# Optimization experiments

Measured on AMD Instinct MI355X. Metric: run time of the kernel, lower is better.

## Reference

```python
import math, functools
import jax, jax.numpy as jnp
from jax import lax

D_MODEL = 1024
BATCH = 4
SEQ = 4096
DEPTH = 1
DEC_BATCH = 128
DEC_SEQ = 4
PAST_LEN = 2048

A_GROUPS = ((128, 1), (512, 4), (2048, 16))
A_HEADS_PER_GROUP = 4
A_HEADS = 12
A_HEAD_DIM = 128
A_WIDTH = A_HEADS * A_HEAD_DIM
A_OUT = A_HEADS_PER_GROUP * A_HEAD_DIM
A_BLOCK = 128
G_HEADS = 8
G_DK = 128
G_DV = 128
G_QK = G_HEADS * G_DK
G_V = G_HEADS * G_DV
G_CONV_CH = 2 * G_QK + G_V
G_CONV = 4
G_CHUNK = 64
N_BRANCH = 2
D_FF = 2816
NORM_EPS = 1e-6
IN_SIZES = (A_WIDTH, A_WIDTH, A_WIDTH, G_CONV_CH, G_V, G_HEADS, G_HEADS, N_BRANCH * D_MODEL)
IN_WIDTH = 3 * A_WIDTH + G_CONV_CH + G_V + 2 * G_HEADS + N_BRANCH * D_MODEL


def _rms(x, w):
    xf = x.astype(jnp.float32)
    y = xf * lax.rsqrt(jnp.mean(xf * xf, axis=-1, keepdims=True) + NORM_EPS)
    return (y * w.astype(jnp.float32)).astype(x.dtype)


def _swiglu(x, w_gu, w_down):
    gate, up = jnp.split(x @ w_gu, 2, axis=-1)
    return (jax.nn.silu(gate) * up) @ w_down


def _split_cols(u, sizes):
    idx, acc = [], 0
    for s in sizes[:-1]:
        acc += s
        idx.append(acc)
    return jnp.split(u, idx, axis=-1)


def _alibi_slopes():
    return jnp.exp2(-8.0 * jnp.arange(1, A_HEADS + 1, dtype=jnp.float32) / A_HEADS)


def _dilated_prompt(q, k, v, window, dil, slopes):
    B, T, H, E = q.shape
    n = T // dil
    nb = -(-n // A_BLOCK)
    npad = nb * A_BLOCK
    wsub = window // dil

    def to_sub(a):
        a = a.reshape(B, n, dil, H, E).transpose(0, 2, 1, 3, 4)
        return jnp.pad(a, ((0, 0), (0, 0), (A_BLOCK, npad - n), (0, 0), (0, 0)))

    def band(a):
        a = to_sub(a)
        prev = a[:, :, :npad].reshape(B, dil, nb, A_BLOCK, H, E)
        cur = a[:, :, A_BLOCK:].reshape(B, dil, nb, A_BLOCK, H, E)
        return jnp.concatenate([prev, cur], axis=3)

    qs = to_sub(q)[:, :, A_BLOCK:].reshape(B, dil, nb, A_BLOCK, H, E)
    kb, vb = band(k), band(v)
    s = jnp.einsum('brnqhe,brnkhe->brnhqk', qs, kb, preferred_element_type=jnp.float32) * (E ** -0.5)
    qi = jnp.arange(A_BLOCK)[:, None]
    kj = jnp.arange(2 * A_BLOCK)[None, :]
    delta = A_BLOCK + qi - kj
    kpos = jnp.arange(nb)[:, None, None] * A_BLOCK + kj[None] - A_BLOCK
    valid = (delta >= 0) & (delta <= wsub) & (kpos >= 0)
    bias = -slopes.astype(jnp.float32)[:, None, None] * (dil * delta).astype(jnp.float32)
    s = jnp.where(valid[:, None], s + bias, -jnp.inf)
    m = jnp.max(s, axis=-1, keepdims=True)
    p = jnp.exp(s - m)
    den = jnp.sum(p, axis=-1)
    o = jnp.einsum('brnhqk,brnkhe->brnqhe', p, vb.astype(jnp.float32)) / jnp.swapaxes(den, -1, -2)[..., None]
    lse = jnp.swapaxes(m[..., 0] + jnp.log(den), -1, -2)
    o = o.reshape(B, dil, npad, H, E)[:, :, :n].transpose(0, 2, 1, 3, 4).reshape(B, T, H, E)
    lse = lse.reshape(B, dil, npad, H)[:, :, :n].transpose(0, 2, 1, 3).reshape(B, T, H)
    return o, lse


def _dilated_sample(q, k, v, kv_buf, window, dil, slopes):
    Bd, S, H, E = q.shape
    wb = kv_buf.shape[1]
    kc = jnp.concatenate([kv_buf[:, :, 0].astype(k.dtype), k], axis=1)
    vc = jnp.concatenate([kv_buf[:, :, 1].astype(v.dtype), v], axis=1)
    j = jnp.arange(window // dil + 1)
    idx = wb + jnp.arange(S)[:, None] - dil * j[None, :]
    valid = idx >= 0
    idx = jnp.maximum(idx, 0)
    kg = kc[:, idx]
    vg = vc[:, idx]
    s = jnp.einsum('bshe,bsjhe->bhsj', q, kg, preferred_element_type=jnp.float32) * (E ** -0.5)
    s = jnp.where(valid, s - slopes.astype(jnp.float32)[:, None, None] * (dil * j).astype(jnp.float32), -jnp.inf)
    m = jnp.max(s, axis=-1, keepdims=True)
    p = jnp.exp(s - m)
    den = jnp.sum(p, axis=-1)
    o = jnp.einsum('bhsj,bsjhe->bshe', p, vg.astype(jnp.float32)) / jnp.swapaxes(den, 1, 2)[..., None]
    lse = jnp.swapaxes(m[..., 0] + jnp.log(den), 1, 2)
    return o, lse


def _merge_groups(outs, lses, dtype):
    o = jnp.stack(outs, axis=0)
    w = jax.nn.softmax(jnp.stack(lses, axis=0), axis=0)
    o = jnp.sum(w[..., None] * o, axis=0)
    B, T = o.shape[:2]
    return o.reshape(B, T, A_OUT).astype(dtype)


def _group_heads(gi):
    return slice(gi * A_HEADS_PER_GROUP, (gi + 1) * A_HEADS_PER_GROUP)


def _attn_prompt(q, k, v, slopes):
    T = q.shape[1]
    outs, lses, rows = [], [], []
    for gi, (win, dil) in enumerate(A_GROUPS):
        hs = _group_heads(gi)
        kg, vg = k[:, :, hs], v[:, :, hs]
        o, l = _dilated_prompt(q[:, :, hs], kg, vg, win, dil, slopes[hs])
        keep = min(win, T)
        rows.append(jnp.stack([kg[:, T - keep:], vg[:, T - keep:]], axis=2))
        outs.append(o)
        lses.append(l)
    return _merge_groups(outs, lses, q.dtype), rows


def _attn_sample(q, k, v, bufs, slopes):
    outs, lses, rows = [], [], []
    for gi, (win, dil) in enumerate(A_GROUPS):
        hs = _group_heads(gi)
        kg, vg = k[:, :, hs], v[:, :, hs]
        o, l = _dilated_sample(q[:, :, hs], kg, vg, bufs[gi], win, dil, slopes[hs])
        rows.append(jnp.stack([kg, vg], axis=2))
        outs.append(o)
        lses.append(l)
    return _merge_groups(outs, lses, q.dtype), rows


def _short_conv(u, buf, w):
    T = u.shape[1]
    full = jnp.concatenate([buf, u], axis=1)
    y = full[:, :T] * w[0]
    for j in range(1, G_CONV):
        y = y + full[:, j:j + T] * w[j]
    return y, full[:, T:]


def _l2norm(x):
    return x * lax.rsqrt(jnp.sum(x * x, axis=-1, keepdims=True) + NORM_EPS)


def _gated_delta_chunked(q, k, v, g, beta, s0):
    B, T, H, _ = q.shape
    C = min(G_CHUNK, T)
    nc = -(-T // C)
    pad = nc * C - T

    def chunks(a):
        a = jnp.pad(a, ((0, 0), (0, pad)) + ((0, 0),) * (a.ndim - 2))
        a = a.reshape((B, nc, C) + a.shape[2:])
        return jnp.moveaxis(a, (1, 3), (0, 2))

    qc, kc, vc, gc, bc = (chunks(a) for a in (q, k, v, g, beta))
    gc = jnp.cumsum(gc, axis=-1)
    incl = jnp.tril(jnp.ones((C, C), bool))
    strict = jnp.tril(jnp.ones((C, C), bool), -1)
    decay = jnp.exp(jnp.where(incl, gc[..., :, None] - gc[..., None, :], -jnp.inf))
    kb = kc * bc[..., None]
    a_low = jnp.where(strict, jnp.einsum('nbhik,nbhjk->nbhij', kb, kc) * decay, 0.0)
    t_mat = a_low + jnp.eye(C, dtype=a_low.dtype)
    solve = functools.partial(lax.linalg.triangular_solve, left_side=True, lower=True, unit_diagonal=True)
    u = solve(t_mat, vc * bc[..., None])
    w = solve(t_mat, kb * jnp.exp(gc)[..., None])
    qk = jnp.einsum('nbhik,nbhjk->nbhij', qc, kc) * decay
    qg = qc * jnp.exp(gc)[..., None]
    kd = kc * jnp.exp(gc[..., -1:] - gc)[..., None]
    g_end = jnp.exp(gc[..., -1])

    def step(s, xs):
        u_i, w_i, qk_i, qg_i, kd_i, ge_i = xs
        v_new = u_i - jnp.einsum('bhck,bhkv->bhcv', w_i, s)
        o_i = jnp.einsum('bhck,bhkv->bhcv', qg_i, s) + jnp.einsum('bhcj,bhjv->bhcv', qk_i, v_new)
        s = s * ge_i[..., None, None] + jnp.einsum('bhck,bhcv->bhkv', kd_i, v_new)
        return s, o_i

    s_end, o = lax.scan(step, s0, (u, w, qk, qg, kd, g_end))
    o = jnp.transpose(o, (1, 0, 3, 2, 4)).reshape(B, nc * C, H, -1)[:, :T]
    return o, s_end


def _gated_deltanet(qkv, z, b_logit, a_logit, conv_buf, s0, conv_w, a_log, dt_bias, norm_w):
    B, T, _ = qkv.shape
    y, conv_new = _short_conv(qkv, conv_buf.astype(qkv.dtype), conv_w)
    y = jax.nn.silu(y.astype(jnp.float32))
    q, k, v = jnp.split(y, [G_QK, 2 * G_QK], axis=-1)
    q = _l2norm(q.reshape(B, T, G_HEADS, G_DK)) * (G_DK ** -0.5)
    k = _l2norm(k.reshape(B, T, G_HEADS, G_DK))
    v = v.reshape(B, T, G_HEADS, G_DV)
    beta = jax.nn.sigmoid(b_logit.astype(jnp.float32))
    g = -jnp.exp(a_log.astype(jnp.float32)) * jax.nn.softplus(a_logit.astype(jnp.float32) + dt_bias.astype(jnp.float32))
    o, s_new = _gated_delta_chunked(q, k, v, g, beta, s0.astype(jnp.float32))
    o = o * lax.rsqrt(jnp.mean(o * o, axis=-1, keepdims=True) + NORM_EPS) * norm_w.astype(jnp.float32)
    o = o * jax.nn.silu(z.astype(jnp.float32).reshape(B, T, G_HEADS, G_DV))
    return o.reshape(B, T, G_V).astype(qkv.dtype), conv_new, s_new


def _layer(x, attn_a, conv_buf, s0, norm_ffn1, w_ffn1_gu, w_ffn1_down, norm_mix, w_in, conv_w,
           gdn_a_log, gdn_dt_bias, gdn_norm, w_proj_a, w_proj_b, w_out, norm_ffn2, w_ffn2_gu, w_ffn2_down):
    B, T, _ = x.shape
    x = x + 0.5 * _swiglu(_rms(x, norm_ffn1), w_ffn1_gu, w_ffn1_down)
    h = _rms(x, norm_mix)
    qa, ka, va, qkv_b, z_b, b_b, a_b, gate = _split_cols(h @ w_in, IN_SIZES)
    heads = lambda t: t.reshape(B, T, A_HEADS, A_HEAD_DIM)
    o_a, kv_rows = attn_a(heads(qa), heads(ka), heads(va))
    o_b, conv_new, s_new = _gated_deltanet(qkv_b, z_b, b_b, a_b, conv_buf, s0, conv_w,
                                           gdn_a_log, gdn_dt_bias, gdn_norm)
    gt = jax.nn.sigmoid(gate.astype(jnp.float32))
    merged = (gt[..., :D_MODEL] * (o_a @ w_proj_a).astype(jnp.float32)
              + gt[..., D_MODEL:] * (o_b @ w_proj_b).astype(jnp.float32))
    x = x + merged.astype(x.dtype) @ w_out
    x = x + 0.5 * _swiglu(_rms(x, norm_ffn2), w_ffn2_gu, w_ffn2_down)
    return x, kv_rows, conv_new, s_new


def setup_inputs(seed: int = 0) -> dict:
    key = jax.random.key(seed)
    ks = jax.random.split(key, 24)
    f32 = jnp.float32
    nrm = lambda k, shape, scale: jax.random.normal(k, shape, f32) * scale
    gain = lambda k, shape: 1.0 + 0.02 * jax.random.normal(k, shape, f32)
    wins = [min(w, PAST_LEN) for (w, _) in A_GROUPS]
    kv_shape = lambda wb: (DEPTH, DEC_BATCH, wb, 2, A_HEADS_PER_GROUP, A_HEAD_DIM)
    dt = jnp.exp(jax.random.uniform(ks[14], (DEPTH, G_HEADS), f32, math.log(1e-3), math.log(0.1)))
    return {
        'x_prompt': nrm(ks[0], (BATCH, SEQ, D_MODEL), 1.0),
        'x_sample': nrm(ks[1], (DEC_BATCH, DEC_SEQ, D_MODEL), 1.0),
        'cache_kv_w128': nrm(ks[2], kv_shape(wins[0]), 1.0),
        'cache_kv_w512': nrm(ks[3], kv_shape(wins[1]), 1.0),
        'cache_kv_w2048': nrm(ks[4], kv_shape(wins[2]), 1.0),
        'state_conv': nrm(ks[5], (DEPTH, DEC_BATCH, G_CONV - 1, G_CONV_CH), 1.0),
        'state_ssm': nrm(ks[6], (DEPTH, DEC_BATCH, G_HEADS, G_DK, G_DV), 0.1),
# ... rest of the reference not shown
```

## Files before the change

### kernel.hip

```cpp
#include <hip/hip_runtime.h>
#include <cstdio>
#include <cstdint>
#define MK_N_LAUNCHES 1
namespace pg8 {
#define PG8_LAS __attribute__((address_space(3)))
typedef unsigned short bf16_t;
typedef short bf16x8 __attribute__((ext_vector_type(8)));
typedef float f32x4 __attribute__((ext_vector_type(4)));
typedef unsigned u32x4 __attribute__((ext_vector_type(4)));
constexpr int BM = 256, BK = 64, HALF = 128, HTB = HALF * BK * 2  , STAGE_BYTES = 8 * HTB, NXCD = 8, WGM = 8;

__host__ __device__ __forceinline__ int lds_byte(int r, int c) { const int st = (r >> 4) * 2 + (c >> 5), rr = r & 15, cc = c & 31, ob = rr * 64 + cc * 2; return st * 1024 + (ob ^ (((ob >> 9) & 1) << 5)); }
__host__ __device__ __forceinline__ void stage_rc(int b, int& R, int& C) { const int st = b / 1024, sb = b % 1024, swz = sb ^ (((sb >> 9) & 1) << 5); R = (st >> 1) * 16 + swz / 64; C = (st & 1) * 32 + (swz % 64) / 2; }
__host__ __device__ __forceinline__ int perm32(int rho) { const int n = rho >> 4, i = rho & 15; return 8 * (i >> 2) + 4 * n + (i & 3); }

struct Unit { int pm, pn; };
struct Gemm { const bf16_t* A; const bf16_t* Bt; int M, N, K; };
struct StaticOrder {
    int nM, nN, nwg, G, c;
    __host__ __device__ void init(int M, int N, int G_, int c_) { nM = M / BM; nN = N / BM; nwg = nM * nN; G = G_; c = c_; }
    __host__ __device__ bool next(int i, Unit& u) const {
        const long L = (long)i * G + c; if (L >= nwg) return false;
        int wgid = (int)L; { const int q = nwg / NXCD, r = nwg % NXCD, xcd = wgid % NXCD, off = wgid / NXCD; wgid = (xcd < r ? xcd * (q + 1) : r * (q + 1) + (xcd - r) * q) + off; }
        const int nig = WGM * nN, gid = wgid / nig, fm = gid * WGM, gsz = (nM - fm) < WGM ? (nM - fm) : WGM;
// ... 497 lines not shown
        if (r < I_GU) { p0_transpose_item(F.in[IN_W2GU], D, NGU, W2A, F.in[IN_NF2], scr, r, F.lane, MapGU()); continue; } r -= I_GU;
        if (r < I_DN) { p0_transpose_item(F.in[IN_W1D], FF, D, W1B, nullptr, scr, r, F.lane, MapId()); continue; } r -= I_DN;
        if (r < I_DN) { p0_transpose_item(F.in[IN_W2D], FF, D, W2B, nullptr, scr, r, F.lane, MapId()); continue; } r -= I_DN;
        if (r < I_IN) { p0_transpose_item(F.in[IN_WIN], D, NIN, WIN, F.in[IN_NMIX], scr, r, F.lane, MapIn()); continue; } r -= I_IN;
        if (r < I_PA) { p0_transpose_item(F.in[IN_WPA], 512, D, WPA, nullptr, scr, r, F.lane, MapId()); continue; } r -= I_PA;
        if (r < I_DD) { p0_transpose_item(F.in[IN_WPB], D, D, WPB, nullptr, scr, r, F.lane, MapId()); continue; } r -= I_DD;
        p0_transpose_item(F.in[IN_WOUT], D, D, WOUT, nullptr, scr, r, F.lane, MapId());
    }
    { const int gt = F.bx * 512 + F.tid, NT = F.G * 512; GAS v4u* z = (GAS v4u*)(WIN + (size_t)NIN * D);
      for (int i = gt; i < (NINP - NIN) * D / 8; i += NT) z[i] = (v4u){0u, 0u, 0u, 0u}; }
    bf16* XB = (bf16*)(F.ws + WS_XB); float* RSTD1 = (float*)(F.ws + WS_RSTD1);
    for (int m0 = gw; m0 < MT; m0 += 2 * NGW) {
        f32x4 v[2][4]; float s[2];
#pragma unroll
        for (int r = 0; r < 2; ++r) { const int m = m0 + r * NGW; s[r] = 0.f;
            if (m < MT) { const float* xrow = (m < MP) ? F.in[IN_XP] + (size_t)m * D : F.in[IN_XS] + (size_t)(m - MP) * D; const GAS f32x4* xr = (const GAS f32x4*)xrow + F.lane;
#pragma unroll
                for (int j = 0; j < 4; ++j) v[r][j] = xr[64 * j]; } }
#pragma unroll
        for (int r = 0; r < 2; ++r) { const int m = m0 + r * NGW;
            if (m < MT) {
#pragma unroll
                for (int j = 0; j < 4; ++j) s[r] += (v[r][j].x * v[r][j].x + v[r][j].y * v[r][j].y) + (v[r][j].z * v[r][j].z + v[r][j].w * v[r][j].w);
                float t = row_sum16(s[r]); t += __shfl_xor(t, 16); t += __shfl_xor(t, 32);
                GAS v2u* o8 = (GAS v2u*)(XB + (size_t)m * D) + F.lane;
#pragma unroll
                for (int j = 0; j < 4; ++j) { v2u w; w.x = pk2(v[r][j].x, v[r][j].y); w.y = pk2(v[r][j].z, v[r][j].w); o8[64 * j] = w; }
                if (F.lane == 0) RSTD1[m] = rsqrtf(t * (1.0f / D) + EPS); } }
    }
}

__device__ __forceinline__ void final_norm(Frame& F) {
    const int gw = F.bx * NWAVES + F.wave, NGW = F.G * NWAVES;
    const float* ssq = (const float*)(F.ctl + CW_SSQ4); const GAS f32x4* nw = (const GAS f32x4*)F.in[IN_NOUT] + F.lane;
    f32x4 g[4];
#pragma unroll
    for (int j = 0; j < 4; ++j) g[j] = nw[64 * j];
    for (int m = gw; m < MT; m += NGW) {
        const float r = rsqrtf(ssq[m] * (1.0f / D) + EPS);
        GAS f32x4* xr = (GAS f32x4*)(F.out + O_Y + (size_t)m * D) + F.lane;
#pragma unroll
        for (int j = 0; j < 4; ++j) { f32x4 v = xr[64 * j]; xr[64 * j] = v * r * g[j]; }
    }
}

template <int K>
__device__ __forceinline__ void skinny_partial(const bf16* A, const bf16* Bt, int r0, int c0, int w, int lane, LAS unsigned char* part) {
    const int m16 = lane & 15, kg = lane >> 4;
    f32x4 acc[2][4];
#pragma unroll
    for (int i = 0; i < 2; ++i)
#pragma unroll
        for (int j = 0; j < 4; ++j) acc[i][j] = (f32x4){0.f, 0.f, 0.f, 0.f};
    const bf16* ap = A + (size_t)(r0 + m16) * K + w * (K / 8) + 8 * kg; const bf16* bp = Bt + (size_t)(c0 + m16) * K + w * (K / 8) + 8 * kg;
#pragma unroll 4
    for (int kb = 0; kb < K / 256; ++kb) {
        bf16x8 a[2], bq[4];
#pragma unroll
        for (int i = 0; i < 2; ++i) a[i] = *(const GAS bf16x8*)(ap + (size_t)16 * i * K + 32 * kb);
#pragma unroll
        for (int j = 0; j < 4; ++j) bq[j] = *(const GAS bf16x8*)(bp + (size_t)16 * j * K + 32 * kb);
#pragma unroll
        for (int i = 0; i < 2; ++i)
#pragma unroll
            for (int j = 0; j < 4; ++j) acc[i][j] = mfma16(bq[j], a[i], acc[i][j]);
    }
#pragma unroll
    for (int i = 0; i < 2; ++i)
#pragma unroll
        for (int j = 0; j < 4; ++j) *(LAS f32x4*)(part + ((w * 8 + i * 4 + j) * 64 + lane) * 16) = acc[i][j];
}
__device__ __forceinline__ f32x4 skinny_reduce(const LAS unsigned char* part, int w, int lane) {
    f32x4 s = {0.f, 0.f, 0.f, 0.f};
#pragma unroll
    for (int p = 0; p < 8; ++p) s = s + *(const LAS f32x4*)(part + ((p * 8 + w) * 64 + lane) * 16);
    return s;
}
template <int K, int MODE>
__device__ __forceinline__ void skinny_resid(Frame& F, const bf16* A, const bf16* Bt, const float* basef, const bf16* baseb, bf16* outb, float* outf, float* ssq, float scale) {
    const int lane = F.lane, w = F.wave, m16 = lane & 15, kg = lane >> 4, wr = w >> 2, wc = w & 3;
    for (int t = F.bx; t < 256; t += F.G) {
        const int r0 = MP + 32 * (t >> 4), c0 = 64 * (t & 15);
        skinny_partial<K>(A, Bt, r0, c0, w, lane, F.ldv);
        WG_BARRIER();
        const f32x4 acc = skinny_reduce(F.ldv, w, lane);
        const int row = r0 + 16 * wr + m16;
        const size_t off = (size_t)row * D + c0 + 16 * wc + 4 * kg;
        f32x4 b;
        if (MODE == 0) b = *(const GAS f32x4*)(basef + off); else { const v2u p = *(const GAS v2u*)(baseb + off); b = (f32x4){bflo(p.x), bfhi(p.x), bflo(p.y), bfhi(p.y)}; }
        const f32x4 v = b + acc * scale;
        if (MODE == 2) *(GAS f32x4*)(outf + off) = v; else { v2u pk; pk.x = pk2(v[0], v[1]); pk.y = pk2(v[2], v[3]); *(GAS v2u*)(outb + off) = pk; }
        float s = (v[0] * v[0] + v[1] * v[1]) + (v[2] * v[2] + v[3] * v[3]);
        s += __shfl_xor(s, 16); s += __shfl_xor(s, 32);
        if (kg == 0) atomicAdd(ssq + row, s);
        WG_BARRIER();
    }
}
__device__ __forceinline__ void skinny_merge(Frame& F, const bf16* OA, const bf16* WPA, const bf16* OB, const bf16* WPB, const bf16* U, bf16* MG) {
    const int lane = F.lane, w = F.wave, m16 = lane & 15, kg = lane >> 4, wr = w >> 2, wc = w & 3;
    for (int t = F.bx; t < 256; t += F.G) {
        const int r0 = MP + 32 * (t >> 4), c0 = 64 * (t & 15);
        skinny_partial<512>(OA, WPA, r0, c0, w, lane, F.ldv);
        skinny_partial<D>(OB, WPB, r0, c0, w, lane, F.ldv + 65536);
        WG_BARRIER();
        const f32x4 aa = skinny_reduce(F.ldv, w, lane), ab = skinny_reduce(F.ldv + 65536, w, lane);
        const int row = r0 + 16 * wr + m16, col = c0 + 16 * wc + 4 * kg;
        const v2u ga = *(const GAS v2u*)(U + (size_t)row * NINP + U_GATE + col), gb = *(const GAS v2u*)(U + (size_t)row * NINP + U_GATE + D + col);
        v2u o; o.x = pk2(sigm(bflo(ga.x)) * aa[0] + sigm(bflo(gb.x)) * ab[0], sigm(bfhi(ga.x)) * aa[1] + sigm(bfhi(gb.x)) * ab[1]);
        o.y = pk2(sigm(bflo(ga.y)) * aa[2] + sigm(bflo(gb.y)) * ab[2], sigm(bfhi(ga.y)) * aa[3] + sigm(bfhi(gb.y)) * ab[3]);
        *(GAS v2u*)(MG + (size_t)row * D + col) = o;
        WG_BARRIER();
    }
}
__device__ __forceinline__ void skinny_ba(Frame& F, const bf16* X1B, const bf16* WIN, const float* ssq, float* BA) {
    const int lane = F.lane, m16 = lane & 15, kg = lane >> 4;
    for (int t = F.bx * NWAVES + F.wave; t < MT / 16; t += F.G * NWAVES) {
        const int row = 16 * t + m16;
        f32x4 acc = {0.f, 0.f, 0.f, 0.f}; { const bf16* ap = X1B + (size_t)row * D + 8 * kg; const bf16* bp = WIN + (size_t)(U_BA + m16) * D + 8 * kg;
#pragma unroll 16
            for (int kb = 0; kb < D / 32; ++kb) acc = mfma16(*(const GAS bf16x8*)(bp + 32 * kb), *(const GAS bf16x8*)(ap + 32 * kb), acc); }
        *(GAS f32x4*)(BA + (size_t)row * 16 + 4 * kg) = acc * rsqrtf(ssq[row] * (1.0f / D) + EPS);
    }
}

constexpr int GP_QR = 0, GP_KR = 17408, GP_KT = 34816, GP_KBG = 53248, GP_BVT = 71680, GP_GKK = 90112, GP_GQK = 107520, GP_TI = 124928, GP_TAB = 134144;
constexpr int GKP = 68;
__device__ __forceinline__ f32x4 mfma4(float a, float b, f32x4 c) { return __builtin_amdgcn_mfma_f32_16x16x4f32(a, b, c, 0, 0, 0); }
__device__ __forceinline__ f32x4 prod_ll(const LAS float* A, int ra, int ca, const LAS float* B, int rb, int cb, f32x4 c, int m16, int kg) {
    const f32x4 av = *(const LAS f32x4*)(A + (ra + m16) * GKP + ca + 4 * kg);
#pragma unroll
    for (int t = 0; t < 4; ++t) c = mfma4(av[t], B[(rb + 4 * kg + t) * GKP + cb + m16], c);
    return c;
}
__device__ __forceinline__ f32x4 prod_lr(const LAS float* A, int ra, int ca, f32x4 x, f32x4 c, int m16, int kg) {
    const f32x4 av = *(const LAS f32x4*)(A + (ra + m16) * GKP + ca + 4 * kg);
#pragma unroll
    for (int t = 0; t < 4; ++t) c = mfma4(av[t], x[t], c);
    return c;
}
__device__ __forceinline__ float softplusf(float x) { return x > 20.f ? x : log1pf(__expf(x)); }

struct PrepIn { v2u raw[19]; v4u zr0, zr1; f32x4 w0, w1, w2, w3; float bl, al; };
__device__ __forceinline__ void prep_fetch(Frame& F, int b, int h, int n, PrepIn& in) {
    const bf16* U = (const bf16*)(F.ws + WS_U); const float* BA = (const float*)(F.ws + WS_BA);
    const int tid = F.tid, row_base = b * SEQ + 64 * n;
    const int gz_t = tid >> 3, gz_c = (tid & 7) * 16;
    in.zr0 = *(const GAS v4u*)(U + (size_t)(row_base + gz_t) * NINP + U_Z + h * 128 + gz_c); in.zr1 = *(const GAS v4u*)(U + (size_t)(row_base + gz_t) * NINP + U_Z + h * 128 + gz_c + 8);
    const int cv_cq = tid & 31, cv_tq = (tid >> 5) & 3, cv_tensor = tid >> 7, cv_cw = cv_tensor * 1024 + h * 128 + 4 * cv_cq, cv_t0 = 16 * cv_tq;
    if (tid < 384) {
        in.w0 = *(const GAS f32x4*)(F.in[IN_CONVW] + cv_cw); in.w1 = *(const GAS f32x4*)(F.in[IN_CONVW] + 3072 + cv_cw); in.w2 = *(const GAS f32x4*)(F.in[IN_CONVW] + 2 * 3072 + cv_cw); in.w3 = *(const GAS f32x4*)(F.in[IN_CONVW] + 3 * 3072 + cv_cw);
#pragma unroll
        for (int i = 0; i < 19; ++i) { const int tok = 64 * n + cv_t0 - 3 + i; in.raw[i] = (v2u){0u, 0u}; if (tok >= 0) in.raw[i] = *(const GAS v2u*)(U + (size_t)(b * SEQ + tok) * NINP + U_QKVB + cv_cw); }
    }
    if (F.wave == 0) { in.bl = BA[(size_t)(row_base + F.lane) * 16 + h]; in.al = BA[(size_t)(row_base + F.lane) * 16 + 8 + h]; }
}
__device__ __forceinline__ void gdn_prep_unit(Frame& F, int b, int h, int n, PrepIn& in, bool has_next, int nb_, int nh_, int nn_, int abl) {
    LAS unsigned char* L = F.ldv;
    LAS float* TAB = (LAS float*)(L + GP_TAB);
    LAS float* GKK = (LAS float*)(L + GP_GKK);
    LAS float* GQK = (LAS float*)(L + GP_GQK);
    const bf16* U = (const bf16*)(F.ws + WS_U); const float* BA = (const float*)(F.ws + WS_BA);
    const int tid = F.tid, lane = F.lane, wave = F.wave;
    const int uidx = (b * 8 + h) * 64 + n;
    unsigned char* rec = F.ws + WS_REC + (size_t)uidx * REC_BYTES;
    const int row_base = b * SEQ + 64 * n;
    const int gz_t = tid >> 3, gz_c = (tid & 7) * 16;
    const int cv_cq = tid & 31, cv_tq = (tid >> 5) & 3, cv_tensor = tid >> 7, cv_c0 = 4 * cv_cq, cv_t0 = 16 * cv_tq;
    if (wave == 0) {
        const int t = lane; const float bl = in.bl, al = in.al;
        const float beta = sigm(bl); const float g = -__expf(F.in[IN_ALOG][h]) * softplusf(al + F.in[IN_DTB][h]);
        float gc = g;
#pragma unroll
        for (int o = 1; o < 64; o <<= 1) { const float v = __shfl_up(gc, o); if (lane >= o) gc += v; }
        const float gl = __shfl(gc, 63);
        TAB[t] = beta; TAB[64 + t] = gc; TAB[128 + t] = __expf(gc); TAB[192 + t] = __expf(gl - gc);
        if (lane == 0) ((float*)(F.ws + WS_GE))[uidx] = __expf(gl);
    }
    WG_BARRIER();
    if (tid < 384 && !(abl & 1)) {
        const int tensor = cv_tensor, c0 = cv_c0, t0 = cv_t0;
        f32x4 x[19];
#pragma unroll
        for (int i = 0; i < 19; ++i) x[i] = (f32x4){bflo(in.raw[i].x), bfhi(in.raw[i].x), bflo(in.raw[i].y), bfhi(in.raw[i].y)};
        const f32x4 w0 = in.w0, w1 = in.w1, w2 = in.w2, w3 = in.w3;
        unsigned tp[4][8];
#pragma unroll
        for (int i = 0; i < 16; ++i) { f32x4 y = w0 * x[i] + w1 * x[i + 1] + w2 * x[i + 2] + w3 * x[i + 3];
#pragma unroll
            for (int e = 0; e < 4; ++e) y[e] = siluf(y[e]);
            if (tensor == 2) y = y * TAB[t0 + i];
            if (tensor < 2) { v2u pk; pk.x = pk2(y[0], y[1]); pk.y = pk2(y[2], y[3]); *(LAS v2u*)(L + (tensor == 0 ? GP_QR : GP_KR) + (t0 + i) * 272 + 2 * c0) = pk; }
            if (tensor > 0) {
#pragma unroll
                for (int e = 0; e < 4; ++e) { const unsigned bq = f2bf(y[e]); if (i & 1) tp[e][i >> 1] |= bq << 16; else tp[e][i >> 1] = bq; } }
        }
        if (tensor > 0) {
#pragma unroll
            for (int e = 0; e < 4; ++e) { LAS unsigned char* dst = L + (tensor == 1 ? GP_KT : GP_BVT) + (c0 + e) * 144 + 2 * t0;
                *(LAS v4u*)dst = (v4u){tp[e][0], tp[e][1], tp[e][2], tp[e][3]}; *(LAS v4u*)(dst + 16) = (v4u){tp[e][4], tp[e][5], tp[e][6], tp[e][7]}; } }
    }
    WG_BARRIER();
    { const unsigned zi[8] = {in.zr0.x, in.zr0.y, in.zr0.z, in.zr0.w, in.zr1.x, in.zr1.y, in.zr1.z, in.zr1.w}; unsigned zo[8];
#pragma unroll
      for (int i = 0; i < 8; ++i) { const float za = bflo(zi[i]), zb = bfhi(zi[i]); const f32x2 nw2 = *(const GAS f32x2*)(F.in[IN_GNORM] + gz_c + 2 * i);
          zo[i] = pk2(za * sigm(za) * nw2[0], zb * sigm(zb) * nw2[1]); }
      *(GAS v4u*)(rec + 73728 + (gz_t * 128 + gz_c) * 2) = (v4u){zo[0], zo[1], zo[2], zo[3]}; *(GAS v4u*)(rec + 73728 + (gz_t * 128 + gz_c + 8) * 2) = (v4u){zo[4], zo[5], zo[6], zo[7]}; }
    if (has_next) prep_fetch(F, nb_, nh_, nn_, in);
    {
        const int m16 = lane & 15, kg = lane >> 4;
        if (!(abl & 2)) for (int job = wave; job < 24; job += 8) {
            int kind, it, jt;
            if (job < 20) { kind = job >= 10; int j = job % 10; it = 0; while (j > it) { j -= it + 1; ++it; } jt = j; }
            else { kind = 2; it = jt = job - 20; }
            const int abase = (kind == 2 ? GP_QR : GP_KR) + (16 * (kind == 1 ? jt : it) + m16) * 272 + 16 * kg;
            const int bbase = (kind == 0 ? GP_KR : GP_QR) + (16 * (kind == 0 ? jt : it) + m16) * 272 + 16 * kg;
            f32x4 acc = {0.f, 0.f, 0.f, 0.f};
#pragma unroll
            for (int kb = 0; kb < 4; ++kb) { const bf16x8 a = *(const LAS bf16x8*)(L + abase + 64 * kb), bb = *(const LAS bf16x8*)(L + bbase + 64 * kb); acc = mfma16(a, bb, acc); }
            if (kind == 0) {
#pragma unroll
                for (int jj = 0; jj < 4; ++jj) GKK[(16 * it + 4 * kg + jj) * GKP + 16 * jt + m16] = acc[jj];
            } else if (kind == 1) {
                *(LAS f32x4*)(GQK + (16 * it + m16) * 68 + 16 * jt + 4 * kg) = acc;
            } else {
#pragma unroll
                for (int jj = 0; jj < 4; ++jj) if (4 * kg + jj == m16) TAB[576 + 16 * it + m16] = acc[jj];
            }
        }
    }
    WG_BARRIER();
    if (tid < 64) {
        const int t = tid; const float rk = rsqrtf(GKK[t * GKP + t] + EPS), rq = rsqrtf(TAB[576 + t] + EPS) * 0.08838834764831845f;
        TAB[256 + t] = rk; TAB[320 + t] = rq; TAB[384 + t] = rq * TAB[128 + t]; TAB[448 + t] = rk * TAB[192 + t]; TAB[512 + t] = rk * TAB[t] * TAB[128 + t];
    }
    WG_BARRIER();
    if (!(abl & 4)) {
        for (int e = tid; e < 4096; e += 512) { const int i = e >> 6, j = e & 63;
            if (j < i) GKK[i * GKP + j] = TAB[i] * TAB[256 + i] * TAB[256 + j] * GKK[i * GKP + j] * __expf(TAB[64 + i] - TAB[64 + j]); }
        const int m16 = lane & 15, kg = lane >> 4;
        { const int it = wave >> 1, kb2 = wave & 1, i = 16 * it + m16; const float sc = TAB[320 + i], gi = TAB[64 + i];
          float o[8];
#pragma unroll
          for (int hlf = 0; hlf < 2; ++hlf) { const int j0 = 32 * kb2 + 16 * hlf + 4 * kg; const f32x4 g = *(const LAS f32x4*)(GQK + i * 68 + j0);
#pragma unroll
              for (int e = 0; e < 4; ++e) { const int j = j0 + e; o[4 * hlf + e] = (j <= i) ? sc * TAB[256 + j] * g[e] * __expf(gi - TAB[64 + j]) : 0.f; } }
          v4u w; w.x = pk2(o[0], o[1]); w.y = pk2(o[2], o[3]); w.z = pk2(o[4], o[5]); w.w = pk2(o[6], o[7]);
          *(GAS v4u*)(rec + 32768 + wave * 1024 + lane * 16) = w; }
#pragma unroll
        for (int r = 0; r < 2; ++r) { const int f = wave * 2 + r, mt = f >> 1, kb2 = f & 1, dk = 16 * mt + m16; float o[8];
#pragma unroll
            for (int hlf = 0; hlf < 2; ++hlf) { const int t0 = 32 * kb2 + 16 * hlf + 4 * kg; const v2u kk = *(const LAS v2u*)(L + GP_KT + dk * 144 + 2 * t0);
                o[4 * hlf + 0] = bflo(kk.x) * TAB[448 + t0]; o[4 * hlf + 1] = bfhi(kk.x) * TAB[448 + t0 + 1]; o[4 * hlf + 2] = bflo(kk.y) * TAB[448 + t0 + 2]; o[4 * hlf + 3] = bfhi(kk.y) * TAB[448 + t0 + 3]; }
            v4u w; w.x = pk2(o[0], o[1]); w.y = pk2(o[2], o[3]); w.z = pk2(o[4], o[5]); w.w = pk2(o[6], o[7]);
            *(GAS v4u*)(rec + 40960 + f * 1024 + lane * 16) = w; }
#pragma unroll
        for (int r = 0; r < 2; ++r) { const int f = wave * 2 + r, mtq = f >> 2, kb = f & 3, t = 16 * mtq + m16; const float sc = TAB[384 + t]; float o[8];
#pragma unroll
            for (int hlf = 0; hlf < 2; ++hlf) { const int d0 = 32 * kb + 16 * hlf + 4 * kg; const v2u qq = *(const LAS v2u*)(L + GP_QR + t * 272 + 2 * d0);
                o[4 * hlf + 0] = bflo(qq.x) * sc; o[4 * hlf + 1] = bfhi(qq.x) * sc; o[4 * hlf + 2] = bflo(qq.y) * sc; o[4 * hlf + 3] = bfhi(qq.y) * sc; }
            v4u w; w.x = pk2(o[0], o[1]); w.y = pk2(o[2], o[3]); w.z = pk2(o[4], o[5]); w.w = pk2(o[6], o[7]);
            *(GAS v4u*)(rec + ((4 + mtq) * 4 + kb) * 1024 + lane * 16) = w; }
        { const int dk = tid >> 2, t0 = (tid & 3) * 16; const v4u a = *(const LAS v4u*)(L + GP_KT + dk * 144 + 2 * t0), bq = *(const LAS v4u*)(L + GP_KT + dk * 144 + 2 * t0 + 16);
          const unsigned wi[8] = {a.x, a.y, a.z, a.w, bq.x, bq.y, bq.z, bq.w}; unsigned wo[8];
#pragma unroll
          for (int i = 0; i < 8; ++i) wo[i] = pk2(bflo(wi[i]) * TAB[512 + t0 + 2 * i], bfhi(wi[i]) * TAB[512 + t0 + 2 * i + 1]);
          *(LAS v4u*)(L + GP_KBG + dk * 144 + 2 * t0) = (v4u){wo[0], wo[1], wo[2], wo[3]}; *(LAS v4u*)(L + GP_KBG + dk * 144 + 2 * t0 + 16) = (v4u){wo[4], wo[5], wo[6], wo[7]}; }
    }
    WG_BARRIER();
    LAS float* TIF = GQK;
    if (!(abl & 8)) {
        const int m16 = lane & 15, kg = lane >> 4;
        if (wave == 0) {
            const LAS float* Ab = GKK + (16 * kg) * GKP + 16 * kg; float r[16];
#pragma unroll
            for (int i = 0; i < 16; ++i) { int lo_ = m16; asm volatile("" : "+v"(lo_)); float a = (lo_ == i) ? 1.f : 0.f;
#pragma unroll
                for (int j4 = 0; j4 < (i + 3) / 4; ++j4) { const f32x4 av = *(const LAS f32x4*)(Ab + i * GKP + 4 * j4);
#pragma unroll
                    for (int e = 0; e < 4; ++e) { const int j = 4 * j4 + e; if (j < i) a -= av[e] * r[j]; } }
                r[i] = a; }
#pragma unroll
            for (int i = 0; i < 16; ++i) TIF[(16 * kg + i) * GKP + 16 * kg + m16] = r[i];
        }
        WG_BARRIER();
        const f32x4 z4 = {0.f, 0.f, 0.f, 0.f};
        if (wave < 3) { const int i = wave + 1, j = wave;
            f32x4 X = prod_ll(GKK, 16 * i, 16 * j, TIF, 16 * j, 16 * j, z4, m16, kg);
            f32x4 T = prod_lr(TIF, 16 * i, 16 * i, X, z4, m16, kg);
#pragma unroll
            for (int jj = 0; jj < 4; ++jj) TIF[(16 * i + 4 * kg + jj) * GKP + 16 * j + m16] = -T[jj]; }
        WG_BARRIER();
        if (wave < 2) { const int i = wave + 2, j = wave;
            f32x4 Y = prod_ll(GKK, 16 * i, 16 * j, TIF, 16 * j, 16 * j, z4, m16, kg);
            Y = prod_ll(GKK, 16 * i, 16 * (j + 1), TIF, 16 * (j + 1), 16 * j, Y, m16, kg);
            f32x4 T = prod_lr(TIF, 16 * i, 16 * i, Y, z4, m16, kg);
#pragma unroll
            for (int jj = 0; jj < 4; ++jj) TIF[(16 * i + 4 * kg + jj) * GKP + 16 * j + m16] = -T[jj]; }
        WG_BARRIER();
        if (wave == 0) {
            f32x4 Y = prod_ll(GKK, 48, 0, TIF, 0, 0, z4, m16, kg);
            Y = prod_ll(GKK, 48, 16, TIF, 16, 0, Y, m16, kg);
            Y = prod_ll(GKK, 48, 32, TIF, 32, 0, Y, m16, kg);
            f32x4 T = prod_lr(TIF, 48, 48, Y, z4, m16, kg);
#pragma unroll
            for (int jj = 0; jj < 4; ++jj) TIF[(48 + 4 * kg + jj) * GKP + m16] = -T[jj]; }
        WG_BARRIER();
        { const int row = tid >> 3, cg = tid & 7; v4u o = {0u, 0u, 0u, 0u};
          if ((cg >> 1) <= (row >> 4)) { const f32x4 a = *(const LAS f32x4*)(TIF + row * GKP + 8 * cg), c = *(const LAS f32x4*)(TIF + row * GKP + 8 * cg + 4);
              o.x = pk2(a[0], a[1]); o.y = pk2(a[2], a[3]); o.z = pk2(c[0], c[1]); o.w = pk2(c[2], c[3]); }
          *(LAS v4u*)(L + GP_TI + row * 144 + 16 * cg) = o; }
    }
    WG_BARRIER();
    if (!(abl & 16)) {
        const int m16 = lane & 15, kg = lane >> 4;
#pragma unroll
        for (int it = 0; it < 4; ++it) {
            f32x4 au = {0.f, 0.f, 0.f, 0.f}, aw = {0.f, 0.f, 0.f, 0.f};
#pragma unroll
            for (int jb = 0; jb < 2; ++jb) {
                const bf16x8 ti = *(const LAS bf16x8*)(L + GP_TI + (16 * it + m16) * 144 + 64 * jb + 16 * kg);
                const bf16x8 bv = *(const LAS bf16x8*)(L + GP_BVT + (16 * wave + m16) * 144 + 64 * jb + 16 * kg);
                const bf16x8 kb = *(const LAS bf16x8*)(L + GP_KBG + (16 * wave + m16) * 144 + 64 * jb + 16 * kg);
                au = mfma16(ti, bv, au);
                aw = mfma16(kb, ti, aw);
            }
            v2u w; w.x = pk2(au[0], au[1]); w.y = pk2(au[2], au[3]);
            *(GAS v2u*)(rec + 57344 + ((wave * 4 + it) * 64 + lane) * 8) = w;
            v2u x; x.x = pk2(aw[0], aw[1]); x.y = pk2(aw[2], aw[3]);
            *(GAS v2u*)(rec + (it * 4 + (wave >> 1)) * 1024 + lane * 16 + (wave & 1) * 8) = x;
        }
    }
    WG_BARRIER();
}

constexpr int SC_BUF = 57344, SC_OT = 2 * SC_BUF, SC_OTB = 17408, SC_RED = SC_OT + 2 * SC_OTB;
static_assert(SC_RED + 2048 <= LDSCTL_OFF, "scan LDS map");
__device__ __forceinline__ void gdn_scan_chain(Frame& F, int bh) {
#ifdef NO_SCAN
    return;
#endif
    LAS unsigned char* L = F.ldv;
    const int tid = F.tid, lane = F.lane, w = F.wave, m16 = lane & 15, kg = lane >> 4;
    const int b = bh >> 3, h = bh & 7;
    const unsigned char* rec0 = F.ws + WS_REC + (size_t)(bh * 64) * REC_BYTES;
    if (w >= 4) {
        const int ht = tid - 256; bf16* OB = (bf16*)(F.ws + WS_OB);
        v4u st[14];
#pragma unroll
        for (int i = 0; i < 14; ++i) st[i] = *(const GAS v4u*)(rec0 + (size_t)(i * 256 + ht) * 16);
#pragma unroll
        for (int i = 0; i < 14; ++i) *(LAS v4u*)(L + (i * 256 + ht) * 16) = st[i];
#pragma unroll
        for (int i = 0; i < 14; ++i) st[i] = *(const GAS v4u*)(rec0 + REC_BYTES + (size_t)(i * 256 + ht) * 16);
        WG_BARRIER();
        for (int m = 0; m < 65; ++m) {
            if (m + 1 <= 63) { LAS unsigned char* nb = L + ((m + 1) & 1) * SC_BUF;
#pragma unroll
                for (int i = 0; i < 14; ++i) *(LAS v4u*)(nb + (i * 256 + ht) * 16) = st[i]; }
            if (m + 2 <= 63) { const unsigned char* rec = rec0 + (size_t)(m + 2) * REC_BYTES;
#pragma unroll
                for (int i = 0; i < 14; ++i) st[i] = *(const GAS v4u*)(rec + (size_t)(i * 256 + ht) * 16); }
            if (m >= 1) {
                const LAS unsigned char* ot = L + SC_OT + ((m - 1) & 1) * SC_OTB; const LAS float* RED = (const LAS float*)(L + SC_RED) + ((m - 1) & 1) * 256;
                const int row0 = b * SEQ + 64 * (m - 1); const unsigned char* gzt = rec0 + (size_t)(m - 1) * REC_BYTES + 73728;
                v4u gv[4];
#pragma unroll
                for (int r = 0; r < 4; ++r) gv[r] = *(const GAS v4u*)(gzt + (size_t)(ht + 256 * r) * 16);
#pragma unroll
                for (int r = 0; r < 4; ++r) { const int idx = ht + 256 * r, row = idx >> 4, ch = idx & 15;
                    const v4u ov = *(const LAS v4u*)(ot + row * 272 + ch * 16); const f32x4 r4 = *(const LAS f32x4*)(RED + row * 4);
                    const float rs = rsqrtf(((r4[0] + r4[1]) + (r4[2] + r4[3])) * (1.0f / 128.0f) + EPS);
                    v4u o; o.x = pk2(bflo(ov.x) * rs * bflo(gv[r].x), bfhi(ov.x) * rs * bfhi(gv[r].x)); o.y = pk2(bflo(ov.y) * rs * bflo(gv[r].y), bfhi(ov.y) * rs * bfhi(gv[r].y));
                    o.z = pk2(bflo(ov.z) * rs * bflo(gv[r].z), bfhi(ov.z) * rs * bfhi(gv[r].z)); o.w = pk2(bflo(ov.w) * rs * bflo(gv[r].w), bfhi(ov.w) * rs * bfhi(gv[r].w));
                    *(GAS v4u*)(OB + (size_t)(row0 + row) * D + h * 128 + ch * 8) = o; } }
            WG_BARRIER();
        }
    } else {
        const float* GE = (const float*)(F.ws + WS_GE) + bh * 64;
        f32x4 S[2][8], P[2][8];
#pragma unroll
        for (int hf = 0; hf < 2; ++hf)
#pragma unroll
            for (int i = 0; i < 8; ++i) { S[hf][i] = (f32x4){0.f, 0.f, 0.f, 0.f}; P[hf][i] = (f32x4){0.f, 0.f, 0.f, 0.f}; }
        WG_BARRIER();
        for (int m = 0; m < 65; ++m) {
            if (m <= 63) {
                const unsigned char* rec = rec0 + (size_t)m * REC_BYTES; const LAS unsigned char* buf = L + (m & 1) * SC_BUF;
                v2u ut[2][4];
#pragma unroll
                for (int hf = 0; hf < 2; ++hf)
#pragma unroll
                    for (int mt = 0; mt < 4; ++mt) ut[hf][mt] = *(const GAS v2u*)(rec + 57344 + (((2 * w + hf) * 4 + mt) * 64 + lane) * 8);
                const float ge = GE[m];
                bf16x8 Sb[2][4];
#pragma unroll
                for (int hf = 0; hf < 2; ++hf)
#pragma unroll
                    for (int kb = 0; kb < 4; ++kb) Sb[hf][kb] = pack8(S[hf][2 * kb], S[hf][2 * kb + 1]);
#pragma unroll
                for (int mt = 0; mt < 8; ++mt) { P[0][mt] = (f32x4){0.f, 0.f, 0.f, 0.f}; P[1][mt] = (f32x4){0.f, 0.f, 0.f, 0.f};
#pragma unroll
                    for (int kb = 0; kb < 4; ++kb) { const bf16x8 a = *(const LAS bf16x8*)(buf + (mt * 4 + kb) * 1024 + lane * 16); P[0][mt] = mfma16(a, Sb[0][kb], P[0][mt]); P[1][mt] = mfma16(a, Sb[1][kb], P[1][mt]); } }
                bf16x8 vb[2][2];
#pragma unroll
                for (int hf = 0; hf < 2; ++hf) { f32x4 vn[4];
#pragma unroll
                    for (int mt = 0; mt < 4; ++mt) { vn[mt][0] = bflo(ut[hf][mt].x) - P[hf][mt][0]; vn[mt][1] = bfhi(ut[hf][mt].x) - P[hf][mt][1]; vn[mt][2] = bflo(ut[hf][mt].y) - P[hf][mt][2]; vn[mt][3] = bfhi(ut[hf][mt].y) - P[hf][mt][3]; }
                    vb[hf][0] = pack8(vn[0], vn[1]); vb[hf][1] = pack8(vn[2], vn[3]); }
#pragma unroll
                for (int mt = 0; mt < 4; ++mt)
#pragma unroll
                    for (int kb2 = 0; kb2 < 2; ++kb2) { const bf16x8 a = *(const LAS bf16x8*)(buf + 32768 + (mt * 2 + kb2) * 1024 + lane * 16); P[0][4 + mt] = mfma16(a, vb[0][kb2], P[0][4 + mt]); P[1][4 + mt] = mfma16(a, vb[1][kb2], P[1][4 + mt]); }
#pragma unroll
                for (int mt = 0; mt < 8; ++mt) { S[0][mt] = S[0][mt] * ge; S[1][mt] = S[1][mt] * ge;
#pragma unroll
                    for (int kb2 = 0; kb2 < 2; ++kb2) { const bf16x8 a = *(const LAS bf16x8*)(buf + 40960 + (mt * 2 + kb2) * 1024 + lane * 16); S[0][mt] = mfma16(a, vb[0][kb2], S[0][mt]); S[1][mt] = mfma16(a, vb[1][kb2], S[1][mt]); } }
                LAS float* RED = (LAS float*)(L + SC_RED) + (m & 1) * 256; LAS unsigned char* ot = L + SC_OT + (m & 1) * SC_OTB;
#pragma unroll
                for (int mt = 0; mt < 4; ++mt)
#pragma unroll
                    for (int jj = 0; jj < 4; jj += 2) { const int t = 16 * mt + 4 * kg + jj;
#pragma unroll
                        for (int hf = 0; hf < 2; ++hf) { const unsigned pr = pk2(P[hf][4 + mt][jj], P[hf][4 + mt][jj + 1]);
                            *(LAS bf16*)(ot + t * 272 + (32 * w + 16 * hf + m16) * 2) = (bf16)(pr & 0xffffu); *(LAS bf16*)(ot + (t + 1) * 272 + (32 * w + 16 * hf + m16) * 2) = (bf16)(pr >> 16); } }
                float mine = 0.f;
#pragma unroll
                for (int mt = 0; mt < 4; ++mt)
#pragma unroll
                    for (int jj = 0; jj < 4; ++jj) { const float q = row_sum16(P[0][4 + mt][jj] * P[0][4 + mt][jj] + P[1][4 + mt][jj] * P[1][4 + mt][jj]); mine = (m16 == 4 * mt + jj) ? q : mine; }
                RED[(16 * (m16 >> 2) + 4 * kg + (m16 & 3)) * 4 + w] = mine;
            }
            WG_BARRIER();
        }
        float* so = F.out + O_SSMP + (size_t)bh * 16384;
#pragma unroll
        for (int hf = 0; hf < 2; ++hf)
#pragma unroll
            for (int mt = 0; mt < 8; ++mt)
#pragma unroll
                for (int jj = 0; jj < 4; ++jj) so[(16 * mt + 4 * kg + jj) * 128 + 32 * w + 16 * hf + m16] = S[hf][mt][jj];
    }
    WG_BARRIER();
}

__device__ __forceinline__ void gdn_sample_unit(Frame& F, int b, int h) {
    LAS float* L = (LAS float*)F.ldv;
    const int tid = F.tid, lane = F.lane, wave = F.wave;
    const bf16* U = (const bf16*)(F.ws + WS_U); const float* BA = (const float*)(F.ws + WS_BA);
    const int row0 = MP + 4 * b;
    const int dv = tid & 127, kq = tid >> 7;
    const float* S0 = F.in[IN_SSSM] + ((size_t)(b * 8 + h) * 128 + 32 * kq) * 128 + dv;
    float s[32];
#pragma unroll
    for (int i = 0; i < 32; ++i) s[i] = S0[(size_t)i * 128];
    LAS float* SC = L + 8704;
    if (tid < 4) { const float bl = BA[(size_t)(row0 + tid) * 16 + h], al = BA[(size_t)(row0 + tid) * 16 + 8 + h];
        SC[tid] = sigm(bl); SC[56 + tid] = -__expf(F.in[IN_ALOG][h]) * softplusf(al + F.in[IN_DTB][h]); }
    if (tid < 384) {
// ... 426 lines not shown
```

Measured before the change: 1.560 ms.

## Overlap triangular inverse on wave 0 with record packing on other waves

The GDN chunk prep now runs the whole 64x64 triangular inverse serially on wave 0. Waves 1-7 meanwhile pack the decayed q, k and GQK records to global memory, plus the k-beta and v-beta scaling in LDS. Four workgroup barriers drop out of the inverse stage, and the barrier after the gate scan goes away. To make that safe, the gate scan moves to wave 7 and the v-by-beta scaling is deferred out of the conv loop. The cost is that the inverse's off-diagonal blocks are now computed serially on one wave, and TIF is relocated into the GP_KR region. That relocation risks LDS aliasing.

```diff
diff --git a/kernel.hip b/kernel.hip
--- a/kernel.hip
+++ b/kernel.hip
@@ -673,7 +673,7 @@
 #pragma unroll
         for (int i = 0; i < 19; ++i) { const int tok = 64 * n + cv_t0 - 3 + i; in.raw[i] = (v2u){0u, 0u}; if (tok >= 0) in.raw[i] = *(const GAS v2u*)(U + (size_t)(b * SEQ + tok) * NINP + U_QKVB + cv_cw); }
     }
-    if (F.wave == 0) { in.bl = BA[(size_t)(row_base + F.lane) * 16 + h]; in.al = BA[(size_t)(row_base + F.lane) * 16 + 8 + h]; }
+    if (F.wave == 7) { in.bl = BA[(size_t)(row_base + F.lane) * 16 + h]; in.al = BA[(size_t)(row_base + F.lane) * 16 + 8 + h]; }
 }
 __device__ __forceinline__ void gdn_prep_unit(Frame& F, int b, int h, int n, PrepIn& in, bool has_next, int nb_, int nh_, int nn_, int abl) {
     LAS unsigned char* L = F.ldv;
@@ -687,7 +687,7 @@
     const int row_base = b * SEQ + 64 * n;
     const int gz_t = tid >> 3, gz_c = (tid & 7) * 16;
     const int cv_cq = tid & 31, cv_tq = (tid >> 5) & 3, cv_tensor = tid >> 7, cv_c0 = 4 * cv_cq, cv_t0 = 16 * cv_tq;
-    if (wave == 0) {
+    if (wave == 7) {
         const int t = lane; const float bl = in.bl, al = in.al;
         const float beta = sigm(bl); const float g = -__expf(F.in[IN_ALOG][h]) * softplusf(al + F.in[IN_DTB][h]);
         float gc = g;
@@ -697,7 +697,6 @@
         TAB[t] = beta; TAB[64 + t] = gc; TAB[128 + t] = __expf(gc); TAB[192 + t] = __expf(gl - gc);
         if (lane == 0) ((float*)(F.ws + WS_GE))[uidx] = __expf(gl);
     }
-    WG_BARRIER();
     if (tid < 384 && !(abl & 1)) {
         const int tensor = cv_tensor, c0 = cv_c0, t0 = cv_t0;
         f32x4 x[19];
@@ -709,7 +708,6 @@
         for (int i = 0; i < 16; ++i) { f32x4 y = w0 * x[i] + w1 * x[i + 1] + w2 * x[i + 2] + w3 * x[i + 3];
 #pragma unroll
             for (int e = 0; e < 4; ++e) y[e] = siluf(y[e]);
-            if (tensor == 2) y = y * TAB[t0 + i];
             if (tensor < 2) { v2u pk; pk.x = pk2(y[0], y[1]); pk.y = pk2(y[2], y[3]); *(LAS v2u*)(L + (tensor == 0 ? GP_QR : GP_KR) + (t0 + i) * 272 + 2 * c0) = pk; }
             if (tensor > 0) {
 #pragma unroll
@@ -758,73 +756,77 @@
     if (!(abl & 4)) {
         for (int e = tid; e < 4096; e += 512) { const int i = e >> 6, j = e & 63;
             if (j < i) GKK[i * GKP + j] = TAB[i] * TAB[256 + i] * TAB[256 + j] * GKK[i * GKP + j] * __expf(TAB[64 + i] - TAB[64 + j]); }
+    }
+    WG_BARRIER();
+    LAS float* TIF = (LAS float*)(L + GP_KR);
+    {
         const int m16 = lane & 15, kg = lane >> 4;
-        { const int it = wave >> 1, kb2 = wave & 1, i = 16 * it + m16; const float sc = TAB[320 + i], gi = TAB[64 + i];
-          float o[8];
-#pragma unroll
-          for (int hlf = 0; hlf < 2; ++hlf) { const int j0 = 32 * kb2 + 16 * hlf + 4 * kg; const f32x4 g = *(const LAS f32x4*)(GQK + i * 68 + j0);
-#pragma unroll
-              for (int e = 0; e < 4; ++e) { const int j = j0 + e; o[4 * hlf + e] = (j <= i) ? sc * TAB[256 + j] * g[e] * __expf(gi - TAB[64 + j]) : 0.f; } }
-          v4u w; w.x = pk2(o[0], o[1]); w.y = pk2(o[2], o[3]); w.z = pk2(o[4], o[5]); w.w = pk2(o[6], o[7]);
-          *(GAS v4u*)(rec + 32768 + wave * 1024 + lane * 16) = w; }
-#pragma unroll
-        for (int r = 0; r < 2; ++r) { const int f = wave * 2 + r, mt = f >> 1, kb2 = f & 1, dk = 16 * mt + m16; float o[8];
-#pragma unroll
-            for (int hlf = 0; hlf < 2; ++hlf) { const int t0 = 32 * kb2 + 16 * hlf + 4 * kg; const v2u kk = *(const LAS v2u*)(L + GP_KT + dk * 144 + 2 * t0);
-                o[4 * hlf + 0] = bflo(kk.x) * TAB[448 + t0]; o[4 * hlf + 1] = bfhi(kk.x) * TAB[448 + t0 + 1]; o[4 * hlf + 2] = bflo(kk.y) * TAB[448 + t0 + 2]; o[4 * hlf + 3] = bfhi(kk.y) * TAB[448 + t0 + 3]; }
-            v4u w; w.x = pk2(o[0], o[1]); w.y = pk2(o[2], o[3]); w.z = pk2(o[4], o[5]); w.w = pk2(o[6], o[7]);
-            *(GAS v4u*)(rec + 40960 + f * 1024 + lane * 16) = w; }
-#pragma unroll
-        for (int r = 0; r < 2; ++r) { const int f = wave * 2 + r, mtq = f >> 2, kb = f & 3, t = 16 * mtq + m16; const float sc = TAB[384 + t]; float o[8];
-#pragma unroll
-            for (int hlf = 0; hlf < 2; ++hlf) { const int d0 = 32 * kb + 16 * hlf + 4 * kg; const v2u qq = *(const LAS v2u*)(L + GP_QR + t * 272 + 2 * d0);
-                o[4 * hlf + 0] = bflo(qq.x) * sc; o[4 * hlf + 1] = bfhi(qq.x) * sc; o[4 * hlf + 2] = bflo(qq.y) * sc; o[4 * hlf + 3] = bfhi(qq.y) * sc; }
-            v4u w; w.x = pk2(o[0], o[1]); w.y = pk2(o[2], o[3]); w.z = pk2(o[4], o[5]); w.w = pk2(o[6], o[7]);
-            *(GAS v4u*)(rec + ((4 + mtq) * 4 + kb) * 1024 + lane * 16) = w; }
-        { const int dk = tid >> 2, t0 = (tid & 3) * 16; const v4u a = *(const LAS v4u*)(L + GP_KT + dk * 144 + 2 * t0), bq = *(const LAS v4u*)(L + GP_KT + dk * 144 + 2 * t0 + 16);
-          const unsigned wi[8] = {a.x, a.y, a.z, a.w, bq.x, bq.y, bq.z, bq.w}; unsigned wo[8];
-#pragma unroll
-          for (int i = 0; i < 8; ++i) wo[i] = pk2(bflo(wi[i]) * TAB[512 + t0 + 2 * i], bfhi(wi[i]) * TAB[512 + t0 + 2 * i + 1]);
-          *(LAS v4u*)(L + GP_KBG + dk * 144 + 2 * t0) = (v4u){wo[0], wo[1], wo[2], wo[3]}; *(LAS v4u*)(L + GP_KBG + dk * 144 + 2 * t0 + 16) = (v4u){wo[4], wo[5], wo[6], wo[7]}; }
-    }
-    WG_BARRIER();
-    LAS float* TIF = GQK;
-    if (!(abl & 8)) {
-        const int m16 = lane & 15, kg = lane >> 4;
-        if (wave == 0) {
-            const LAS float* Ab = GKK + (16 * kg) * GKP + 16 * kg; float r[16];
-#pragma unroll
-            for (int i = 0; i < 16; ++i) { int lo_ = m16; asm volatile("" : "+v"(lo_)); float a = (lo_ == i) ? 1.f : 0.f;
-#pragma unroll
-                for (int j4 = 0; j4 < (i + 3) / 4; ++j4) { const f32x4 av = *(const LAS f32x4*)(Ab + i * GKP + 4 * j4);
-#pragma unroll
-                    for (int e = 0; e < 4; ++e) { const int j = 4 * j4 + e; if (j < i) a -= av[e] * r[j]; } }
-                r[i] = a; }
-#pragma unroll
-            for (int i = 0; i < 16; ++i) TIF[(16 * kg + i) * GKP + 16 * kg + m16] = r[i];
+        if (wave == 0) { if (!(abl & 8)) {
+            { const LAS float* Ab = GKK + (16 * kg) * GKP + 16 * kg; float r[16];
+#pragma unroll
+              for (int i = 0; i < 16; ++i) { int lo_ = m16; asm volatile("" : "+v"(lo_)); float a = (lo_ == i) ? 1.f : 0.f;
+#pragma unroll
+                  for (int j4 = 0; j4 < (i + 3) / 4; ++j4) { const f32x4 av = *(const LAS f32x4*)(Ab + i * GKP + 4 * j4);
+#pragma unroll
+                      for (int e = 0; e < 4; ++e) { const int j = 4 * j4 + e; if (j < i) a -= av[e] * r[j]; } }
+                  r[i] = a; }
+#pragma unroll
+              for (int i = 0; i < 16; ++i) TIF[(16 * kg + i) * GKP + 16 * kg + m16] = r[i]; }
+            const f32x4 z4 = {0.f, 0.f, 0.f, 0.f};
+#pragma unroll
+            for (int i = 1; i < 4; ++i) { const int j = i - 1;
+                f32x4 X = prod_ll(GKK, 16 * i, 16 * j, TIF, 16 * j, 16 * j, z4, m16, kg);
+                f32x4 T = prod_lr(TIF, 16 * i, 16 * i, X, z4, m16, kg);
+#pragma unroll
+                for (int jj = 0; jj < 4; ++jj) TIF[(16 * i + 4 * kg + jj) * GKP + 16 * j + m16] = -T[jj]; }
+#pragma unroll
+            for (int i = 2; i < 4; ++i) { const int j = i - 2;
+                f32x4 Y = prod_ll(GKK, 16 * i, 16 * j, TIF, 16 * j, 16 * j, z4, m16, kg);
+                Y = prod_ll(GKK, 16 * i, 16 * (j + 1), TIF, 16 * (j + 1), 16 * j, Y, m16, kg);
+                f32x4 T = prod_lr(TIF, 16 * i, 16 * i, Y, z4, m16, kg);
+#pragma unroll
+                for (int jj = 0; jj < 4; ++jj) TIF[(16 * i + 4 * kg + jj) * GKP + 16 * j + m16] = -T[jj]; }
+            {
+                f32x4 Y = prod_ll(GKK, 48, 0, TIF, 0, 0, z4, m16, kg);
+                Y = prod_ll(GKK, 48, 16, TIF, 16, 0, Y, m16, kg);
+                Y = prod_ll(GKK, 48, 32, TIF, 32, 0, Y, m16, kg);
+                f32x4 T = prod_lr(TIF, 48, 48, Y, z4, m16, kg);
+#pragma unroll
+                for (int jj = 0; jj < 4; ++jj) TIF[(48 + 4 * kg + jj) * GKP + m16] = -T[jj]; }
+        } } else if (!(abl & 4)) {
+            for (int job = wave - 1; job < 40; job += 7) {
+                float o[8]; unsigned char* dst;
+                if (job < 8) {
+                    const int it = job >> 1, kb2 = job & 1, i = 16 * it + m16; const float sc = TAB[320 + i], gi = TAB[64 + i];
+#pragma unroll
+                    for (int hlf = 0; hlf < 2; ++hlf) { const int j0 = 32 * kb2 + 16 * hlf + 4 * kg; const f32x4 g = *(const LAS f32x4*)(GQK + i * 68 + j0);
+#pragma unroll
+                        for (int e = 0; e < 4; ++e) { const int j = j0 + e; o[4 * hlf + e] = (j <= i) ? sc * TAB[256 + j] * g[e] * __expf(gi - TAB[64 + j]) : 0.f; } }
+                    dst = rec + 32768 + job * 1024;
+                } else if (job < 24) {
+                    const int f = job - 8, mt = f >> 1, kb2 = f & 1, dk = 16 * mt + m16;
+#pragma unroll
+                    for (int hlf = 0; hlf < 2; ++hlf) { const int t0 = 32 * kb2 + 16 * hlf + 4 * kg; const v2u kk = *(const LAS v2u*)(L + GP_KT + dk * 144 + 2 * t0);
+                        o[4 * hlf + 0] = bflo(kk.x) * TAB[448 + t0]; o[4 * hlf + 1] = bfhi(kk.x) * TAB[448 + t0 + 1]; o[4 * hlf + 2] = bflo(kk.y) * TAB[448 + t0 + 2]; o[4 * hlf + 3] = bfhi(kk.y) * TAB[448 + t0 + 3]; }
+                    dst = rec + 40960 + f * 1024;
+                } else {
+                    const int f = job - 24, mtq = f >> 2, kb = f & 3, t = 16 * mtq + m16; const float sc = TAB[384 + t];
+#pragma unroll
+                    for (int hlf = 0; hlf < 2; ++hlf) { const int d0 = 32 * kb + 16 * hlf + 4 * kg; const v2u qq = *(const LAS v2u*)(L + GP_QR + t * 272 + 2 * d0);
+                        o[4 * hlf + 0] = bflo(qq.x) * sc; o[4 * hlf + 1] = bfhi(qq.x) * sc; o[4 * hlf + 2] = bflo(qq.y) * sc; o[4 * hlf + 3] = bfhi(qq.y) * sc; }
+                    dst = rec + ((4 + mtq) * 4 + kb) * 1024;
+                }
+                v4u wv; wv.x = pk2(o[0], o[1]); wv.y = pk2(o[2], o[3]); wv.z = pk2(o[4], o[5]); wv.w = pk2(o[6], o[7]);
+                *(GAS v4u*)(dst + lane * 16) = wv;
+            }
+            for (int q = tid - 64; q < 1024; q += 448) { const int isv = q >> 9, row = (q & 511) >> 2, t0 = (q & 3) * 16, tb = isv ? 0 : 512;
+                const LAS unsigned char* src = L + (isv ? GP_BVT : GP_KT) + row * 144 + 2 * t0; LAS unsigned char* dstl = L + (isv ? GP_BVT : GP_KBG) + row * 144 + 2 * t0;
+                const v4u a = *(const LAS v4u*)src, bq = *(const LAS v4u*)(src + 16);
+                const unsigned wi[8] = {a.x, a.y, a.z, a.w, bq.x, bq.y, bq.z, bq.w}; unsigned wo[8];
+#pragma unroll
+                for (int i = 0; i < 8; ++i) wo[i] = pk2(bflo(wi[i]) * TAB[tb + t0 + 2 * i], bfhi(wi[i]) * TAB[tb + t0 + 2 * i + 1]);
+                *(LAS v4u*)dstl = (v4u){wo[0], wo[1], wo[2], wo[3]}; *(LAS v4u*)(dstl + 16) = (v4u){wo[4], wo[5], wo[6], wo[7]}; }
         }
-        WG_BARRIER();
-        const f32x4 z4 = {0.f, 0.f, 0.f, 0.f};
-        if (wave < 3) { const int i = wave + 1, j = wave;
-            f32x4 X = prod_ll(GKK, 16 * i, 16 * j, TIF, 16 * j, 16 * j, z4, m16, kg);
-            f32x4 T = prod_lr(TIF, 16 * i, 16 * i, X, z4, m16, kg);
-#pragma unroll
-            for (int jj = 0; jj < 4; ++jj) TIF[(16 * i + 4 * kg + jj) * GKP + 16 * j + m16] = -T[jj]; }
-        WG_BARRIER();
-        if (wave < 2) { const int i = wave + 2, j = wave;
-            f32x4 Y = prod_ll(GKK, 16 * i, 16 * j, TIF, 16 * j, 16 * j, z4, m16, kg);
-            Y = prod_ll(GKK, 16 * i, 16 * (j + 1), TIF, 16 * (j + 1), 16 * j, Y, m16, kg);
-            f32x4 T = prod_lr(TIF, 16 * i, 16 * i, Y, z4, m16, kg);
-#pragma unroll
-            for (int jj = 0; jj < 4; ++jj) TIF[(16 * i + 4 * kg + jj) * GKP + 16 * j + m16] = -T[jj]; }
-        WG_BARRIER();
-        if (wave == 0) {
-            f32x4 Y = prod_ll(GKK, 48, 0, TIF, 0, 0, z4, m16, kg);
-            Y = prod_ll(GKK, 48, 16, TIF, 16, 0, Y, m16, kg);
-            Y = prod_ll(GKK, 48, 32, TIF, 32, 0, Y, m16, kg);
-            f32x4 T = prod_lr(TIF, 48, 48, Y, z4, m16, kg);
-#pragma unroll
-            for (int jj = 0; jj < 4; ++jj) TIF[(48 + 4 * kg + jj) * GKP + m16] = -T[jj]; }
         WG_BARRIER();
         { const int row = tid >> 3, cg = tid & 7; v4u o = {0u, 0u, 0u, 0u};
           if ((cg >> 1) <= (row >> 4)) { const f32x4 a = *(const LAS f32x4*)(TIF + row * GKP + 8 * cg), c = *(const LAS f32x4*)(TIF + row * GKP + 8 * cg + 4);
```

Result: no change. 1.533 ms (-1.8%).
